# Performance work log

Hardware: AMD Instinct MI355X
Metric: run time of the kernel (lower is better)

Reference implementation:

```python
import math
import jax, jax.numpy as jnp
from jax import lax

D_MODEL = 2048
BATCH = 32
SEQ = 256
DEPTH = 4
DEC_BATCH = 2
DEC_SEQ = 1024

GRID_W = 64
N_MIXERS = 2
N_GDN = (DEPTH + 1) // 2
N_POOL = DEPTH // 2
GDN_HEADS = 16
GDN_DK = 128
GDN_DV = 128
GDN_QK = GDN_HEADS * GDN_DK
GDN_VW = GDN_HEADS * GDN_DV
GDN_PROJ = 2 * GDN_QK + 2 * GDN_VW + 4 * GDN_HEADS
CONV_K = 5
CONV_PAD = CONV_K // 2
CHUNK = 64
POOL_WINDOWS = (2, 4, 8, 16)
POOL_GROUP = D_MODEL // len(POOL_WINDOWS)
D_FF = 128 * ((8 * D_MODEL // 3 + 127) // 128)
N_MOD = 9
RMS_EPS = 1e-6
L2_EPS = 1e-6
POS_BASE = 10000.0


def rmsnorm(x, g):
    xf = x.astype(jnp.float32)
    y = xf * lax.rsqrt(jnp.mean(xf * xf, axis=-1, keepdims=True) + RMS_EPS)
    return (y * g.astype(jnp.float32)).astype(x.dtype)


def mod_norm(x, mod, s, g):
    return rmsnorm(x, g) * (1 + mod[:, :, 3 * s + 1]) + mod[:, :, 3 * s]


def grid_pos_embed(n_tok, dtype):
    rows = n_tok // GRID_W
    idx = jnp.arange(rows * GRID_W)
    r = (idx // GRID_W).astype(jnp.float32)
    col = (idx % GRID_W).astype(jnp.float32)
    n_freq = D_MODEL // 4
    freqs = jnp.exp(-math.log(POS_BASE) * jnp.arange(n_freq, dtype=jnp.float32) / n_freq)
    ar = r[:, None] * freqs
    ac = col[:, None] * freqs
    return jnp.concatenate([jnp.sin(ar), jnp.cos(ar), jnp.sin(ac), jnp.cos(ac)], axis=-1).astype(dtype)


def swiglu(h, w_in, w_out):
    gu = jnp.einsum('btd,df->btf', h, w_in)
    gate, up = jnp.split(gu, 2, axis=-1)
    return jnp.einsum('btf,fd->btd', jax.nn.silu(gate) * up, w_out)


def centred_short_conv(u, w):
    t = u.shape[1]
    up = jnp.pad(u, ((0, 0), (CONV_PAD, CONV_PAD), (0, 0)))
    acc = up[:, 0:t] * w[0]
    for j in range(1, CONV_K):
        acc = acc + up[:, j:j + t] * w[j]
    return jax.nn.silu(acc)


def l2norm(x):
    return x * lax.rsqrt(jnp.sum(x * x, axis=-1, keepdims=True) + L2_EPS)


def gated_delta_chunked(q, k, v, g, beta, s0):
    b, t, h, _ = q.shape
    dv = v.shape[-1]
    n = t // CHUNK

    def blk(a):
        a = a.reshape((b, n, CHUNK, h) + a.shape[3:])
        return jnp.moveaxis(a, 3, 1)

    q, k, v, g, beta = blk(q), blk(k), blk(v), blk(g), blk(beta)
    gam = jnp.cumsum(g, axis=-1)
    diff = gam[..., :, None] - gam[..., None, :]
    idx = jnp.arange(CHUNK)
    incl = idx[:, None] >= idx[None, :]
    strict = idx[:, None] > idx[None, :]
    dec_incl = jnp.exp(jnp.where(incl, diff, -jnp.inf))
    dec_strict = jnp.where(strict, dec_incl, 0.0)
    a_kk = beta[..., None] * jnp.einsum('bhncd,bhnsd->bhncs', k, k) * dec_strict
    rhs_w = k * (beta * jnp.exp(gam))[..., None]
    rhs_u = v * beta[..., None]
    w_mat = lax.linalg.triangular_solve(a_kk, rhs_w, left_side=True, lower=True, unit_diagonal=True)
    u_mat = lax.linalg.triangular_solve(a_kk, rhs_u, left_side=True, lower=True, unit_diagonal=True)
    a_qk = jnp.einsum('bhncd,bhnsd->bhncs', q, k) * dec_incl
    q_g = q * jnp.exp(gam)[..., None]
    k_d = k * jnp.exp(gam[..., -1:] - gam)[..., None]
    c_dec = jnp.exp(gam[..., -1])
    xs = tuple(jnp.moveaxis(a, 2, 0) for a in (w_mat, u_mat, a_qk, q_g, k_d, c_dec))

    def step(s, inp):
        w_c, u_c, aqk_c, qg_c, kd_c, dec_c = inp
        v_new = u_c - jnp.einsum('bhcd,bhde->bhce', w_c, s)
        o_c = jnp.einsum('bhcd,bhde->bhce', qg_c, s) + jnp.einsum('bhcs,bhse->bhce', aqk_c, v_new)
        s = s * dec_c[..., None, None] + jnp.einsum('bhcd,bhce->bhde', kd_c, v_new)
        return s, o_c

    s_fin, o = lax.scan(step, s0, xs)
    o = jnp.transpose(o, (1, 0, 3, 2, 4)).reshape(b, t, h, dv)
    return o, s_fin


def gdn_mixer(h, s0, w_in, conv_w, a_log, dt_bias, norm_g, w_out):
    b, t, _ = h.shape
    f32 = jnp.float32
    proj = jnp.einsum('btd,dp->btp', h, w_in)
    qkv = centred_short_conv(proj[..., :2 * GDN_QK + GDN_VW], conv_w).astype(f32)
    q = l2norm(qkv[..., :GDN_QK].reshape(b, t, GDN_HEADS, GDN_DK)) * (GDN_DK ** -0.5)
    k = l2norm(qkv[..., GDN_QK:2 * GDN_QK].reshape(b, t, GDN_HEADS, GDN_DK))
    v = qkv[..., 2 * GDN_QK:].reshape(b, t, GDN_HEADS, GDN_DV)
    z = proj[..., 2 * GDN_QK + GDN_VW:2 * GDN_QK + 2 * GDN_VW].astype(f32).reshape(b, t, GDN_HEADS, GDN_DV)
    ab = proj[..., 2 * GDN_QK + 2 * GDN_VW:].astype(f32).reshape(b, t, 2, 2, GDN_HEADS)
    g = -jnp.exp(a_log.astype(f32)) * jax.nn.softplus(ab[..., 0, :] + dt_bias.astype(f32))
    beta = jax.nn.sigmoid(ab[..., 1, :])
    s0 = s0.astype(f32)
    o_f, s_f = gated_delta_chunked(q, k, v, g[:, :, 0], beta[:, :, 0], s0[:, 0])
    fl = lambda a: jnp.flip(a, axis=1)
    o_b, s_b = gated_delta_chunked(fl(q), fl(k), fl(v), fl(g[:, :, 1]), fl(beta[:, :, 1]), s0[:, 1])
    o = o_f + fl(o_b)
    o = o * lax.rsqrt(jnp.mean(o * o, axis=-1, keepdims=True) + RMS_EPS) * norm_g.astype(f32) * jax.nn.silu(z)
    out = jnp.einsum('btv,vd->btd', o.reshape(b, t, GDN_VW).astype(h.dtype), w_out)
    return out, jnp.stack([s_f, s_b], axis=1)


def pool_mixer(h, w, scale):
    b, t, _ = h.shape
    hf = h.astype(jnp.float32)
    cs = jnp.concatenate([jnp.zeros((b, 1, D_MODEL), jnp.float32), jnp.cumsum(hf, axis=1)], axis=1)
    pos = jnp.arange(t)
    outs = []
    for gi, win in enumerate(POOL_WINDOWS):
        lo = jnp.maximum(pos - win // 2, 0)
        hi = jnp.minimum(pos + win - win // 2, t)
        sl = slice(gi * POOL_GROUP, (gi + 1) * POOL_GROUP)
        csg = cs[..., sl]
        mean = (jnp.take(csg, hi, axis=1) - jnp.take(csg, lo, axis=1)) / (hi - lo).astype(jnp.float32)[None, :, None]
        outs.append(jnp.einsum('btc,cd->btd', (mean - hf[..., sl]).astype(h.dtype), w[gi]))
    return jnp.concatenate(outs, axis=-1) * scale


def setup_inputs(seed: int = 0) -> dict:
    key = jax.random.key(seed)
    ks = jax.random.split(key, 24)
    nrm = lambda k, shape, s: jax.random.normal(k, shape, jnp.float32) * s
    dt = jnp.exp(jax.random.uniform(ks[13], (N_GDN, 2, GDN_HEADS), jnp.float32, math.log(0.001), math.log(0.1)))
    return {
        'x_prompt': nrm(ks[0], (BATCH, SEQ, D_MODEL), 1.0),
        'x_sample': nrm(ks[1], (DEC_BATCH, DEC_SEQ, D_MODEL), 1.0),
        'state_gdn': nrm(ks[2], (DEC_BATCH, N_GDN, 2, GDN_HEADS, GDN_DK, GDN_DV), 0.5),
        'c': nrm(ks[3], (DEC_BATCH, D_MODEL), 1.0),
        'c_ctx': nrm(ks[4], (D_MODEL,), 1.0),
        'w_mod': nrm(ks[5], (DEPTH, D_MODEL, N_MOD * D_MODEL), 0.5 * D_MODEL ** -0.5),
        'b_mod': nrm(ks[6], (DEPTH, N_MOD * D_MODEL), 0.01),
        'norm_g': 1.0 + nrm(ks[7], (DEPTH, 3, D_MODEL), 0.02),
        'ffn_w_in': nrm(ks[8], (DEPTH, 2, D_MODEL, 2 * D_FF), D_MODEL ** -0.5),
        'ffn_w_out': nrm(ks[9], (DEPTH, 2, D_FF, D_MODEL), D_FF ** -0.5),
        'gdn_w_in': nrm(ks[10], (N_GDN, D_MODEL, GDN_PROJ), D_MODEL ** -0.5),
        'gdn_conv': nrm(ks[11], (N_GDN, CONV_K, 2 * GDN_QK + GDN_VW), CONV_K ** -0.5),
        'gdn_a_log': jnp.log(jax.random.uniform(ks[12], (N_GDN, 2, GDN_HEADS), jnp.float32, 1.0, 16.0)),
        'gdn_dt_bias': dt + jnp.log(-jnp.expm1(-dt)),
        'gdn_norm_g': 1.0 + nrm(ks[14], (N_GDN, GDN_DV), 0.02),
        'gdn_w_out': nrm(ks[15], (N_GDN, GDN_VW, D_MODEL), GDN_VW ** -0.5),
        'pool_w': nrm(ks[16], (N_POOL, len(POOL_WINDOWS), POOL_GROUP, POOL_GROUP), POOL_GROUP ** -0.5),
        'pool_scale': 1.0 + nrm(ks[17], (N_POOL, D_MODEL), 0.02),
        'final_g': 1.0 + nrm(ks[18], (D_MODEL,), 0.02),
    }


def reference(x_prompt, x_sample, state_gdn, c, c_ctx, w_mod, b_mod, norm_g, ffn_w_in, ffn_w_out,
              gdn_w_in, gdn_conv, gdn_a_log, gdn_dt_bias, gdn_norm_g, gdn_w_out, pool_w, pool_scale, final_g):
    xp = x_prompt
    xs = x_sample + grid_pos_embed(x_sample.shape[1], x_sample.dtype)[None]
    sc = jax.nn.silu(c)
    sctx = jax.nn.silu(c_ctx)[None]
    new_states = []
    for l in range(DEPTH):
        mp = (sctx @ w_mod[l] + b_mod[l]).reshape(1, 1, N_MOD, D_MODEL)
        ms = (sc @ w_mod[l] + b_mod[l]).reshape(-1, 1, N_MOD, D_MODEL)
        xp = xp + 0.5 * mp[:, :, 2] * swiglu(mod_norm(xp, mp, 0, norm_g[l, 0]), ffn_w_in[l, 0], ffn_w_out[l, 0])
        xs = xs + 0.5 * ms[:, :, 2] * swiglu(mod_norm(xs, ms, 0, norm_g[l, 0]), ffn_w_in[l, 0], ffn_w_out[l, 0])
        hp = mod_norm(xp, mp, 1, norm_g[l, 1])
        hs = mod_norm(xs, ms, 1, norm_g[l, 1])
        mi = l // N_MIXERS
        if l % N_MIXERS == 0:
            gw = (gdn_w_in[mi], gdn_conv[mi], gdn_a_log[mi], gdn_dt_bias[mi], gdn_norm_g[mi], gdn_w_out[mi])
            s_zero = jnp.zeros((xp.shape[0], 2, GDN_HEADS, GDN_DK, GDN_DV), jnp.float32)
            op, sp = gdn_mixer(hp, s_zero, *gw)
            os_, _ = gdn_mixer(hs, state_gdn[:, mi], *gw)
            new_states.append(sp)
        else:
            op = pool_mixer(hp, pool_w[mi], pool_scale[mi])
            os_ = pool_mixer(hs, pool_w[mi], pool_scale[mi])
        xp = xp + mp[:, :, 5] * op
        xs = xs + ms[:, :, 5] * os_
        xp = xp + 0.5 * mp[:, :, 8] * swiglu(mod_norm(xp, mp, 2, norm_g[l, 2]), ffn_w_in[l, 1], ffn_w_out[l, 1])
        xs = xs + 0.5 * ms[:, :, 8] * swiglu(mod_norm(xs, ms, 2, norm_g[l, 2]), ffn_w_in[l, 1], ffn_w_out[l, 1])
    y_prompt = rmsnorm(xp, final_g)
    y_sample = rmsnorm(xs, final_g)
    new_state_gdn = jnp.stack(new_states, axis=1).astype(state_gdn.dtype)
    return (y_prompt, y_sample, new_state_gdn)
```

## Files before the change

### kernel.hip

```cpp
#include <hip/hip_runtime.h>
#include <cstdio>
#include <cstdint>

#define GAS __attribute__((address_space(1)))
#define LAS __attribute__((address_space(3)))
typedef unsigned short bf16_t;
typedef short bf16x8 __attribute__((ext_vector_type(8)));
typedef short bf16x4 __attribute__((ext_vector_type(4)));
typedef float f32x4 __attribute__((ext_vector_type(4)));
typedef float f32x2 __attribute__((ext_vector_type(2)));
typedef unsigned u32x4 __attribute__((ext_vector_type(4)));
typedef unsigned u32x2 __attribute__((ext_vector_type(2)));

constexpr int D = 2048, NCTX = 8192, NLAT = 2048, MTOK = 10240, DEPTH = 4, DFF = 5504, NGU = 11008;
constexpr int NPROJ = 8256, NPROJ_PAD = 8448, NMOD = 9, NQKV = 6144, NMODC = NMOD * D;
constexpr int SEQ = 256, DSEQ = 1024, NB = 32, NDB = 2, HEADS = 16, DKV = 128, CHUNK = 64;
constexpr float RMS_EPS = 1e-6f, L2_EPS = 1e-6f;

constexpr size_t MiB = 1u << 20;
constexpr size_t WS_CTL = 0, CTL_ZERO_BYTES = 1 * MiB;
constexpr size_t WS_MODP = 1 * MiB;
constexpr size_t WS_MODS = 8 * MiB;
constexpr size_t WS_RSTD = 9 * MiB;
constexpr size_t WS_GG = 10 * MiB;
// ... 370 lines not shown
    }
}
__device__ __forceinline__ void prologue_b(const Frame& F_in, const Args& a) {
    OPAQUE_FRAME(F);
    const GAS float* pp = (const GAS float*)(a.ws + WS_MODP); GAS float* mo = (GAS float*)(a.ws + WS_MODS);
    for (int i = F.vcu * 512 + F.tid; i < 4 * 3 * NMODC; i += F.G * 512) {
        const int l = i / (3 * NMODC), n = i % NMODC; float s = a.b_mod[l * NMODC + n];
#pragma unroll
        for (int ks = 0; ks < 8; ++ks) s += pp[(size_t)ks * (4 * 3 * NMODC) + i];
        mo[i] = s;
    }
}

__device__ __forceinline__ void norm_phase(const Frame& F_in, const Args& a, const float* ng, const float* modbase  , int s) {
    OPAQUE_FRAME(F);
    const int gw = F.vcu * NWAVES + F.wave, NGW = F.G * NWAVES;
    const GAS f32x4* g4 = (const GAS f32x4*)ng + F.lane;
    for (int m = gw; m < MTOK; m += NGW) {
        const int grp = m < NCTX ? 0 : 1 + ((m - NCTX) >> 10);
        const GAS f32x4* xr = (const GAS f32x4*)(a.ws + WS_X) + (size_t)m * (D / 4) + F.lane;
        const GAS f32x4* sh = (const GAS f32x4*)((const GAS float*)modbase + (size_t)grp * NMODC + (3 * s) * D) + F.lane;
        const GAS f32x4* sc = sh + D / 4;
        f32x4 v[8]; float ss = 0.f;
#pragma unroll
        for (int j = 0; j < 8; ++j) { v[j] = xr[64 * j]; ss += (v[j].x * v[j].x + v[j].y * v[j].y) + (v[j].z * v[j].z + v[j].w * v[j].w); }
        const float r = 1.0f / sqrtf(wave_sum(ss) * (1.0f / D) + RMS_EPS);
        GAS u32x2* o = (GAS u32x2*)((GAS bf16_t*)(a.ws + WS_H) + (size_t)m * D) + F.lane;
#pragma unroll
        for (int j = 0; j < 8; ++j) { const f32x4 gg = g4[64 * j], s1 = sc[64 * j], s0 = sh[64 * j]; const f32x4 h = (v[j] * r * gg) * (s1 + 1.0f) + s0;
            u32x2 w; w.x = cvt_pk_bf16(h.x, h.y); w.y = cvt_pk_bf16(h.z, h.w); o[64 * j] = w; }
    }
}
__device__ __forceinline__ void final_phase(const Frame& F_in, const Args& a) {
    OPAQUE_FRAME(F);
    const int gw = F.vcu * NWAVES + F.wave, NGW = F.G * NWAVES;
    const GAS f32x4* g4 = (const GAS f32x4*)a.final_g + F.lane;
    for (int m = gw; m < MTOK; m += NGW) {
        const GAS f32x4* xr = (const GAS f32x4*)(a.ws + WS_X) + (size_t)m * (D / 4) + F.lane;
        f32x4 v[8]; float ss = 0.f;
#pragma unroll
        for (int j = 0; j < 8; ++j) { v[j] = xr[64 * j]; ss += (v[j].x * v[j].x + v[j].y * v[j].y) + (v[j].z * v[j].z + v[j].w * v[j].w); }
        const float r = 1.0f / sqrtf(wave_sum(ss) * (1.0f / D) + RMS_EPS);
        GAS f32x4* o = (GAS f32x4*)a.out + (size_t)m * (D / 4) + F.lane;
#pragma unroll
        for (int j = 0; j < 8; ++j) o[64 * j] = v[j] * r * g4[64 * j];
    }
}
__device__ __forceinline__ void rstd_phase(const Frame& F_in, const Args& a) {
    OPAQUE_FRAME(F);
    const int gw = F.vcu * NWAVES + F.wave, NGW = F.G * NWAVES;
    for (int m = gw; m < MTOK; m += NGW) {
        const GAS f32x4* xr = (const GAS f32x4*)(a.ws + WS_X) + (size_t)m * (D / 4) + F.lane;
        float ss = 0.f;
#pragma unroll
        for (int j = 0; j < 8; ++j) { const f32x4 v = xr[64 * j]; ss += (v.x * v.x + v.y * v.y) + (v.z * v.z + v.w * v.w); }
        const float r = 1.0f / sqrtf(wave_sum(ss) * (1.0f / D) + RMS_EPS);
        if (F.lane == 0) __hip_atomic_store((GAS float*)(a.ws + WS_RSTD) + m, r, __ATOMIC_RELAXED, __HIP_MEMORY_SCOPE_AGENT);
    }
}
__device__ __forceinline__ void pool_pre_phase(const Frame& F_in, const Args& a, const float* ng, const float* modbase) {
    OPAQUE_FRAME(F);
    const GAS float* X = (const GAS float*)(a.ws + WS_X); const GAS float* RS = (const GAS float*)(a.ws + WS_RSTD);
    for (int task = F.vcu * 512 + F.tid; task < 640 * 512; task += F.G * 512) {
        const int seg = task >> 9, cq = task & 511, r0 = seg * 16, col = cq * 4, gi = cq >> 7, half = 1 << gi;
        const int s0 = r0 < NCTX ? (r0 & ~(SEQ - 1)) : NCTX + ((r0 - NCTX) & ~(DSEQ - 1));
        const int s1 = s0 + (r0 < NCTX ? SEQ : DSEQ);
        const int grp = r0 < NCTX ? 0 : 1 + ((r0 - NCTX) >> 10);
        const f32x4 gs = *(const GAS f32x4*)((const GAS float*)ng + col) * (*(const GAS f32x4*)((const GAS float*)modbase + (size_t)grp * NMODC + 4 * D + col) + 1.0f);
        int lo = r0 - half; if (lo < s0) lo = s0; int hi = r0 + half; if (hi > s1) hi = s1;
        f32x4 sum = {0.f, 0.f, 0.f, 0.f};
        for (int r = lo; r < hi; ++r) sum += *(const GAS f32x4*)(X + (size_t)r * D + col) * RS[r];
        for (int t = r0; t < r0 + 16; ++t) {
            const f32x4 own = *(const GAS f32x4*)(X + (size_t)t * D + col) * RS[t];
            const float inv = 1.0f / (float)(hi - lo);
            const f32x4 o = gs * (sum * inv - own);
            u32x2 w; w.x = cvt_pk_bf16(o.x, o.y); w.y = cvt_pk_bf16(o.z, o.w);
            *(GAS u32x2*)((GAS bf16_t*)(a.ws + WS_H) + (size_t)t * D + col) = w;
            if (t + half < s1) { sum += *(const GAS f32x4*)(X + (size_t)(t + half) * D + col) * RS[t + half]; ++hi; }
            if (t - half >= s0) { sum -= *(const GAS f32x4*)(X + (size_t)(t - half) * D + col) * RS[t - half]; ++lo; }
        }
    }
}

__device__ __forceinline__ void gdn_prep_phase(const Frame& F_in, const Args& a, int mi) {
    OPAQUE_FRAME(F);
    const GAS bf16_t* P = (const GAS bf16_t*)(a.ws + WS_P); GAS bf16_t* Q = (GAS bf16_t*)(a.ws + WS_QKV);
    const int ch8 = F.tid & 15, rr = F.tid >> 4;
    for (int unit = F.vcu; unit < 160 * 16; unit += F.G) {
        const int blk = unit >> 4, h = unit & 15, r0 = blk * 64;
        const int s0 = r0 < NCTX ? (r0 & ~(SEQ - 1)) : NCTX + ((r0 - NCTX) & ~(DSEQ - 1));
        const int s1 = s0 + (r0 < NCTX ? SEQ : DSEQ);
        if (F.tid < 128) {
            const int c = F.tid & 63, dir = F.tid >> 6, tok = r0 + c;
            const GAS float* ab = (const GAS float*)(a.ws + WS_AB) + (size_t)tok * 64 + dir * 32 + h;
            const float xa = ab[0] + a.gdn_dt_bias[(mi * 2 + dir) * 16 + h], xb = ab[16];
            const float sp = (xa > 20.f) ? xa : log1pf(expf(xa));
            const float g = -expf(a.gdn_a_log[(mi * 2 + dir) * 16 + h]) * sp;
            const float be = 1.0f / (1.0f + expf(-xb));
            __hip_atomic_store((GAS float*)(a.ws + WS_GG) + ((size_t)dir * MTOK + tok) * 16 + h, g, __ATOMIC_RELAXED, __HIP_MEMORY_SCOPE_AGENT);
            __hip_atomic_store((GAS float*)(a.ws + WS_GB) + ((size_t)dir * MTOK + tok) * 16 + h, be, __ATOMIC_RELAXED, __HIP_MEMORY_SCOPE_AGENT);
        }
#pragma unroll 1
        for (int ten = 0; ten < 3; ++ten) {
            const int chan = ten * D + h * DKV + ch8 * 8;
            float w[5][8];
#pragma unroll
            for (int j = 0; j < 5; ++j) { const GAS f32x4* wp = (const GAS f32x4*)((const GAS float*)a.gdn_conv + ((size_t)mi * 5 + j) * NQKV + chan); const f32x4 w0 = wp[0], w1 = wp[1];
                w[j][0] = w0.x; w[j][1] = w0.y; w[j][2] = w0.z; w[j][3] = w0.w; w[j][4] = w1.x; w[j][5] = w1.y; w[j][6] = w1.z; w[j][7] = w1.w; }
#pragma unroll
            for (int ps = 0; ps < 2; ++ps) {
                const int tok = r0 + rr + 32 * ps;
                float acc[8] = {0.f, 0.f, 0.f, 0.f, 0.f, 0.f, 0.f, 0.f};
#pragma unroll
                for (int j = 0; j < 5; ++j) { const int t = tok + j - 2;
                    u32x4 u = {0u, 0u, 0u, 0u}; if (t >= s0 && t < s1) u = *(const GAS u32x4*)(P + (size_t)t * 8192 + chan);
                    acc[0] = fmaf(bf_lo(u.x), w[j][0], acc[0]); acc[1] = fmaf(bf_hi(u.x), w[j][1], acc[1]); acc[2] = fmaf(bf_lo(u.y), w[j][2], acc[2]); acc[3] = fmaf(bf_hi(u.y), w[j][3], acc[3]);
                    acc[4] = fmaf(bf_lo(u.z), w[j][4], acc[4]); acc[5] = fmaf(bf_hi(u.z), w[j][5], acc[5]); acc[6] = fmaf(bf_lo(u.w), w[j][6], acc[6]); acc[7] = fmaf(bf_hi(u.w), w[j][7], acc[7]); }
                float ss = 0.f;
#pragma unroll
                for (int i = 0; i < 8; ++i) { acc[i] = silu_f(acc[i]); ss += acc[i] * acc[i]; }
                if (ten < 2) {
                    ss += __shfl_xor(ss, 1); ss += __shfl_xor(ss, 2); ss += __shfl_xor(ss, 4); ss += __shfl_xor(ss, 8);
                    float sc = 1.0f / sqrtf(ss + L2_EPS); if (ten == 0) sc *= 0.08838834764831845f;
#pragma unroll
                    for (int i = 0; i < 8; ++i) acc[i] *= sc;
                }
                u32x4 o; o.x = cvt_pk_bf16(acc[0], acc[1]); o.y = cvt_pk_bf16(acc[2], acc[3]); o.z = cvt_pk_bf16(acc[4], acc[5]); o.w = cvt_pk_bf16(acc[6], acc[7]);
                *(GAS u32x4*)(Q + (size_t)tok * NQKV + chan) = o;
            }
        }
    }
}
__device__ __forceinline__ void gdn_post_phase(const Frame& F_in, const Args& a, int mi) {
    OPAQUE_FRAME(F);
    const int gw = F.vcu * NWAVES + F.wave, NGW = F.G * NWAVES;
    const GAS float* O0 = (const GAS float*)(a.ws + WS_O); const GAS float* O1 = O0 + (size_t)MTOK * D;
    for (int m = gw; m < MTOK; m += NGW) {
#pragma unroll
        for (int j = 0; j < 8; ++j) {
            const int e0 = 4 * (F.lane + 64 * j);
            const f32x4 o = *(const GAS f32x4*)(O0 + (size_t)m * D + e0) + *(const GAS f32x4*)(O1 + (size_t)m * D + e0);
            float ss = (o.x * o.x + o.y * o.y) + (o.z * o.z + o.w * o.w);
            ss += __shfl_xor(ss, 1); ss += __shfl_xor(ss, 2); ss += __shfl_xor(ss, 4); ss += __shfl_xor(ss, 8); ss += __shfl_xor(ss, 16);
            const float r = 1.0f / sqrtf(ss * (1.0f / DKV) + RMS_EPS);
            const f32x4 ng = *(const GAS f32x4*)((const GAS float*)a.gdn_norm_g + mi * DKV + (e0 & 127));
            const u32x2 zz = *(const GAS u32x2*)((const GAS bf16_t*)(a.ws + WS_P) + (size_t)m * 8192 + NQKV + e0);
            f32x4 v = o * r * ng; v.x *= silu_f(bf_lo(zz.x)); v.y *= silu_f(bf_hi(zz.x)); v.z *= silu_f(bf_lo(zz.y)); v.w *= silu_f(bf_hi(zz.y));
            u32x2 w; w.x = cvt_pk_bf16(v.x, v.y); w.y = cvt_pk_bf16(v.z, v.w);
            *(GAS u32x2*)((GAS bf16_t*)(a.ws + WS_H) + (size_t)m * D + e0) = w;
        }
    }
}

constexpr int SC_Z = 0, SC_Q = 34816, SC_K = 52224, SC_V = 69632, SC_AKK = 88064, SC_TW = 106496, SC_TU = 115712, SC_AQK = 124928, SC_WN = 134144, SC_G = 151552;
__device__ __forceinline__ int off256(int row, int cb) { return row * 272 + cb; }
__device__ __forceinline__ int off128(int row, int cb) { return row * 144 + cb; }
__device__ __forceinline__ bf16x8 ldf256(LAS unsigned char* base, int row0, int ks, int fr, int fq) { return *(const LAS bf16x8*)(base + off256(row0 + fr, 64 * ks + 16 * fq)); }
__device__ __forceinline__ bf16x8 ldf128(LAS unsigned char* base, int row0, int ks, int fr, int fq) { return *(const LAS bf16x8*)(base + off128(row0 + fr, 64 * ks + 16 * fq)); }
__device__ __forceinline__ bf16x8 ldtr256(LAS unsigned char* base, int n0, int ks, int fr, int fq) {
    const int q = fr >> 2, p = fr & 3, r = 32 * ks + 8 * fq + q, cb = 2 * (n0 + 4 * p);
    const bf16x4 lo = __builtin_amdgcn_ds_read_tr16_b64_v4i16((LAS bf16x4*)(base + off256(r, cb)));
    const bf16x4 hi = __builtin_amdgcn_ds_read_tr16_b64_v4i16((LAS bf16x4*)(base + off256(r + 4, cb)));
    return __builtin_shufflevector(lo, hi, 0, 1, 2, 3, 4, 5, 6, 7);
}
#define MFMA16(a, b, c) __builtin_amdgcn_mfma_f32_16x16x32_bf16(a, b, c, 0, 0, 0)

__device__ __forceinline__ void scan_item(const Frame& F, const Args& a, int mi, int islat, int b, int h, int dir) {
    LAS unsigned char* L = F.lds;
    const int w = F.wave; int lane = F.lane; asm volatile("" : "+v"(lane)); const int fr = lane & 15, fq = lane >> 4;
    const int T = islat ? DSEQ : SEQ, t0 = islat ? NCTX + b * DSEQ : b * SEQ, nchunk = T / CHUNK;
    LAS float* gam = (LAS float*)(L + SC_G); LAS float* bet = gam + 64; LAS float* eg = gam + 128; LAS float* edl = gam + 192;
    const GAS bf16_t* Qc = (const GAS bf16_t*)(a.ws + WS_QKV);
    GAS float* Og = (GAS float*)(a.ws + WS_O) + (size_t)dir * MTOK * D;
    f32x4 accz[8];
    if (islat) {
        const GAS float* sp = (const GAS float*)a.state_gdn + ((((size_t)b * 2 + mi) * 2 + dir) * 16 + h) * (DKV * DKV);
#pragma unroll
        for (int dkt = 0; dkt < 8; ++dkt)
#pragma unroll
            for (int r = 0; r < 4; ++r) accz[dkt][r] = sp[(size_t)(16 * dkt + 4 * fq + r) * DKV + 16 * w + fr];
    } else {
#pragma unroll
        for (int dkt = 0; dkt < 8; ++dkt) accz[dkt] = (f32x4){0.f, 0.f, 0.f, 0.f};
    }
#pragma unroll
    for (int dkt = 0; dkt < 8; ++dkt) { u32x2 z; z.x = cvt_pk_bf16(accz[dkt][0], accz[dkt][1]); z.y = cvt_pk_bf16(accz[dkt][2], accz[dkt][3]);
        *(LAS u32x2*)(L + SC_Z + off256(16 * w + fr, 2 * (16 * dkt + 4 * fq))) = z; }

    for (int n = 0; n < nchunk; ++n) {
        LAS unsigned char *bZ = L + SC_Z, *bQ = L + SC_Q, *bK = L + SC_K, *bV = L + SC_V, *bAKK = L + SC_AKK, *bTW = L + SC_TW, *bTU = L + SC_TU, *bAQK = L + SC_AQK, *bWN = L + SC_WN;
        asm volatile("" : "+v"(bZ), "+v"(bQ), "+v"(bK), "+v"(bV), "+v"(bAKK), "+v"(bTW), "+v"(bTU), "+v"(bAQK), "+v"(bWN));
        if (w == 0) {
            const int tok = dir ? t0 + T - 1 - (64 * n + lane) : t0 + 64 * n + lane;
            const float g = ((const GAS float*)(a.ws + WS_GG))[((size_t)dir * MTOK + tok) * 16 + h];
            const float be = ((const GAS float*)(a.ws + WS_GB))[((size_t)dir * MTOK + tok) * 16 + h];
            float cs = g;
#pragma unroll
            for (int o = 1; o < 64; o <<= 1) { const float t = __shfl_up(cs, o); if (lane >= o) cs += t; }
            const float last = __shfl(cs, 63);
            gam[lane] = cs; bet[lane] = be; eg[lane] = fast_exp(cs); edl[lane] = fast_exp(last - cs);
        }
        {
            const int ch8 = F.tid & 15, rr = F.tid >> 4;
#pragma unroll
            for (int ps = 0; ps < 2; ++ps) {
                const int c = rr + 32 * ps; const int tok = dir ? t0 + T - 1 - (64 * n + c) : t0 + 64 * n + c;
                const GAS bf16_t* src = Qc + (size_t)tok * NQKV + h * DKV + ch8 * 8;
                const u32x4 q = *(const GAS u32x4*)src, k = *(const GAS u32x4*)(src + D), v = *(const GAS u32x4*)(src + 2 * D);
                const int o = off256(c, ch8 * 16);
                *(LAS u32x4*)(bQ + o) = q; *(LAS u32x4*)(bK + o) = k; *(LAS u32x4*)(bV + o) = v;
            }
        }
        __syncthreads();
        {
            const int tsel = w >> 2, st = w & 3;
            bf16x8 af[4];
#pragma unroll
            for (int ks = 0; ks < 4; ++ks) af[ks] = ldf256(bK, 16 * st, ks, fr, fq);
            LAS unsigned char* Bsrc = tsel ? bQ : bK;
#pragma unroll
            for (int ct = 0; ct < 4; ++ct) {
                f32x4 acc = {0.f, 0.f, 0.f, 0.f};
                if (ct >= st) {
#pragma unroll
                    for (int ks = 0; ks < 4; ++ks) acc = MFMA16(af[ks], ldf256(Bsrc, 16 * ct, ks, fr, fq), acc);
                }
                const int c = 16 * ct + fr, s0 = 16 * st + 4 * fq;
                const float gc = gam[c], bc = bet[c];
                f32x4 o;
#pragma unroll
                for (int r = 0; r < 4; ++r) { const int s = s0 + r; const float e = fast_exp(gc - gam[s]);
                    o[r] = tsel ? ((c >= s) ? acc[r] * e : 0.f) : ((c > s) ? bc * acc[r] * e : 0.f); }
                if (tsel) { u32x2 wv; wv.x = cvt_pk_bf16(o[0], o[1]); wv.y = cvt_pk_bf16(o[2], o[3]); *(LAS u32x2*)(bAQK + off128(c, 2 * s0)) = wv; }
                else *(LAS f32x4*)(bAKK + c * 256 + s0 * 4) = o;
            }
        }
        __syncthreads();
        if (w == 0) {
            float t[64];
#pragma unroll
            for (int c = 0; c < 64; ++c) {
                float a0 = -*(const LAS float*)(bAKK + c * 256 + lane * 4), a1 = 0.f, a2 = 0.f, a3 = 0.f;
#pragma unroll
                for (int s4 = 0; s4 < c; s4 += 4) {
                    const f32x4 av = *(const LAS f32x4*)(bAKK + c * 256 + s4 * 4);
                    a0 = fmaf(-av.x, t[s4], a0);
                    if (s4 + 1 < c) a1 = fmaf(-av.y, t[s4 + 1], a1);
                    if (s4 + 2 < c) a2 = fmaf(-av.z, t[s4 + 2], a2);
                    if (s4 + 3 < c) a3 = fmaf(-av.w, t[s4 + 3], a3);
                }
                t[c] = (a0 + a1) + (a2 + a3);
            }
            const float fu = bet[lane], fw = fu * eg[lane];
#pragma unroll
            for (int c = 0; c < 64; ++c) {
                *(LAS bf16_t*)(bTW + off128(c, 2 * lane)) = (bf16_t)(cvt_pk_bf16(t[c] * fw, 0.f) & 0xffffu);
                *(LAS bf16_t*)(bTU + off128(c, 2 * lane)) = (bf16_t)(cvt_pk_bf16(t[c] * fu, 0.f) & 0xffffu);
            }
            *(LAS bf16_t*)(bTW + off128(lane, 2 * lane)) = (bf16_t)(cvt_pk_bf16(fw, 0.f) & 0xffffu);
            *(LAS bf16_t*)(bTU + off128(lane, 2 * lane)) = (bf16_t)(cvt_pk_bf16(fu, 0.f) & 0xffffu);
        }
        __syncthreads();
        f32x4 accu[4];
        {
            bf16x8 kt[2], vt[2];
#pragma unroll
            for (int ks = 0; ks < 2; ++ks) { kt[ks] = ldtr256(bK, 16 * w, ks, fr, fq); vt[ks] = ldtr256(bV, 16 * w, ks, fr, fq); }
#pragma unroll
            for (int ct = 0; ct < 4; ++ct) {
                f32x4 aw = {0.f, 0.f, 0.f, 0.f}; accu[ct] = (f32x4){0.f, 0.f, 0.f, 0.f};
#pragma unroll
                for (int ks = 0; ks < 2; ++ks) { aw = MFMA16(kt[ks], ldf128(bTW, 16 * ct, ks, fr, fq), aw); accu[ct] = MFMA16(ldf128(bTU, 16 * ct, ks, fr, fq), vt[ks], accu[ct]); }
                u32x2 wv; wv.x = cvt_pk_bf16(-aw[0], -aw[1]); wv.y = cvt_pk_bf16(-aw[2], -aw[3]);
                *(LAS u32x2*)(bWN + off256(16 * ct + fr, 2 * (16 * w + 4 * fq))) = wv;
            }
        }
        __syncthreads();
        {
            bf16x8 zf[4];
#pragma unroll
            for (int ks = 0; ks < 4; ++ks) zf[ks] = ldf256(bZ, 16 * w, ks, fr, fq);
#pragma unroll
            for (int ct = 0; ct < 4; ++ct) {
#pragma unroll
                for (int ks = 0; ks < 4; ++ks) accu[ct] = MFMA16(ldf256(bWN, 16 * ct, ks, fr, fq), zf[ks], accu[ct]);
                const int c0 = 16 * ct + 4 * fq, dv = 16 * w + fr;
                u32x2 v1, v2; v1.x = cvt_pk_bf16(accu[ct][0], accu[ct][1]); v1.y = cvt_pk_bf16(accu[ct][2], accu[ct][3]);
                v2.x = cvt_pk_bf16(accu[ct][0] * edl[c0], accu[ct][1] * edl[c0 + 1]); v2.y = cvt_pk_bf16(accu[ct][2] * edl[c0 + 2], accu[ct][3] * edl[c0 + 3]);
                *(LAS u32x2*)(bV + off128(dv, 2 * c0)) = v1; *(LAS u32x2*)(bAKK + off128(dv, 2 * c0)) = v2;
            }
            bf16x8 vf[2], vd[2];
#pragma unroll
            for (int ks = 0; ks < 2; ++ks) { vf[ks] = ldf128(bV, 16 * w, ks, fr, fq); vd[ks] = ldf128(bAKK, 16 * w, ks, fr, fq); }
#pragma unroll
            for (int ct = 0; ct < 4; ++ct) {
                f32x4 ao = {0.f, 0.f, 0.f, 0.f};
#pragma unroll
                for (int ks = 0; ks < 4; ++ks) ao = MFMA16(zf[ks], ldf256(bQ, 16 * ct, ks, fr, fq), ao);
                const int c = 16 * ct + fr; ao = ao * eg[c];
#pragma unroll
                for (int ks = 0; ks < 2; ++ks) ao = MFMA16(vf[ks], ldf128(bAQK, 16 * ct, ks, fr, fq), ao);
                const int tok = dir ? t0 + T - 1 - (64 * n + c) : t0 + 64 * n + c;
                *(GAS f32x4*)(Og + (size_t)tok * D + h * DKV + 16 * w + 4 * fq) = ao;
            }
            const float cdec = eg[63];
#pragma unroll
            for (int dkt = 0; dkt < 8; ++dkt) {
                accz[dkt] = accz[dkt] * cdec;
#pragma unroll
                for (int ks = 0; ks < 2; ++ks) accz[dkt] = MFMA16(ldtr256(bK, 16 * dkt, ks, fr, fq), vd[ks], accz[dkt]);
                u32x2 z; z.x = cvt_pk_bf16(accz[dkt][0], accz[dkt][1]); z.y = cvt_pk_bf16(accz[dkt][2], accz[dkt][3]);
                *(LAS u32x2*)(bZ + off256(16 * w + fr, 2 * (16 * dkt + 4 * fq))) = z;
            }
        }
        __syncthreads();
    }
    if (!islat) {
        GAS float* sp = (GAS float*)a.out + (size_t)MTOK * D + ((((size_t)b * 2 + mi) * 2 + dir) * 16 + h) * (DKV * DKV);
#pragma unroll
        for (int dkt = 0; dkt < 8; ++dkt)
#pragma unroll
            for (int r = 0; r < 4; ++r) sp[(size_t)(16 * dkt + 4 * fq + r) * DKV + 16 * w + fr] = accz[dkt][r];
    }
}
__device__ __forceinline__ void gdn_scan_phase(const Frame& F, const Args& a, int mi) {
    const int c = F.vcu;
    const int nit = (F.G == 256) ? (c < 64 ? 2 : 5) : (64 + 1024 - c + F.G - 1) / F.G;
    for (int j = 0; j < nit; ++j) {
        int i;
        if (F.G == 256) i = (c < 64) ? (j == 0 ? c : 64 + c) : 64 + 64 + (c - 64) * 5 + j; else i = c + j * F.G;
        const int islat = i < 64; const int q = islat ? i : i - 64;
        scan_item(F, a, mi, islat, q >> 5, (q >> 1) & 15, q & 1);
    }
}

__global__ void __launch_bounds__(NWAVES * 64, 2) fwd_kernel(Args a) {
    extern __shared__ __attribute__((aligned(16))) unsigned char lds_raw[];
    Frame F;
    F.lds = (LAS unsigned char*)lds_raw;
    F.tid = threadIdx.x; F.lane = F.tid & 63; F.wave = __builtin_amdgcn_readfirstlane(F.tid >> 6);
    F.G = gridDim.x; { const int bx = blockIdx.x; F.vcu = (F.G % 8 == 0) ? (bx % 8) * (F.G / 8) + bx / 8 : bx; }
    volatile LAS unsigned* MISC = (volatile LAS unsigned*)(F.lds + MISC_OFF);
    for (int u = F.tid; u < (LDS_BYTES - MISC_OFF) / 4; u += NWAVES * 64) MISC[u] = 0u;
    __syncthreads();
    unsigned char* ws = a.ws;
    XcdBarrier bar = xcd_barrier_post((unsigned*)(ws + WS_CTL) + 4096, MISC + 8);
#define GRID_BAR() xcd_barrier(bar)
    const float* mods = (const float*)(ws + WS_MODS);

    prologue_a(F, a);
    GRID_BAR();
    prologue_b(F, a);
    GRID_BAR();

    for (int l = 0; l < DEPTH; ++l) {
        const float* modl = mods + (size_t)l * 3 * NMODC;
        const int mi = l >> 1;
        norm_phase(F, a, a.norm_g + (size_t)(l * 3 + 0) * D, modl, 0);
        GRID_BAR();
        { pg8::Gemm g{(const bf16_t*)(ws + WS_H), (const bf16_t*)(ws + WS_BT1 + (size_t)(l * 2 + 0) * SZ_BT1), D, D, D};
          pg8::StaticOrder S; S.init(MTOK / 256, NGU / 256, F.G, (int)blockIdx.x, 0);
          pg8::EpiSwiGLU E{(bf16_t*)(ws + WS_ACT)};
          pg8::gemm_phase<pg8::EpiSwiGLU>(F.lds, g, S, E); }
        GRID_BAR();
        { pg8::Gemm g{(const bf16_t*)(ws + WS_ACT), (const bf16_t*)(ws + WS_BT2 + (size_t)(l * 2 + 0) * SZ_BT2), DFF, DFF, DFF};
          pg8::StaticOrder S; S.init(MTOK / 256, D / 256, F.G, (int)blockIdx.x, 0);
          pg8::EpiResid E{(float*)(ws + WS_X), modl + 2 * D, nullptr, 0.5f};
          pg8::gemm_phase<pg8::EpiResid>(F.lds, g, S, E); }
        GRID_BAR();
        if ((l & 1) == 0) {
            norm_phase(F, a, a.norm_g + (size_t)(l * 3 + 1) * D, modl, 1);
            GRID_BAR();
            { pg8::Gemm g{(const bf16_t*)(ws + WS_H), (const bf16_t*)(ws + WS_BTG + (size_t)mi * SZ_BTG), D, D, D};
              pg8::StaticOrder S; S.init(MTOK / 256, NPROJ_PAD / 256, F.G, (int)blockIdx.x, 0);
              pg8::EpiProj E{(bf16_t*)(ws + WS_P), (float*)(ws + WS_AB)};
              pg8::gemm_phase<pg8::EpiProj>(F.lds, g, S, E); }
            GRID_BAR();
            gdn_prep_phase(F, a, mi);
            GRID_BAR();
            gdn_scan_phase(F, a, mi);
            GRID_BAR();
            gdn_post_phase(F, a, mi);
            GRID_BAR();
            { pg8::Gemm g{(const bf16_t*)(ws + WS_H), (const bf16_t*)(ws + WS_BTO + (size_t)mi * SZ_BTO), D, D, D};
              pg8::StaticOrder S; S.init(MTOK / 256, D / 256, F.G, (int)blockIdx.x, 0);
              pg8::EpiResid E{(float*)(ws + WS_X), modl + 5 * D, nullptr, 1.0f};
              pg8::gemm_phase<pg8::EpiResid>(F.lds, g, S, E); }
            GRID_BAR();
        } else {
            rstd_phase(F, a);
            GRID_BAR();
            pool_pre_phase(F, a, a.norm_g + (size_t)(l * 3 + 1) * D, modl);
            GRID_BAR();
            { pg8::Gemm g{(const bf16_t*)(ws + WS_H), (const bf16_t*)(ws + WS_BTP + (size_t)mi * SZ_BTP), D, 512, 512};
              pg8::StaticOrder S; S.init(MTOK / 256, D / 256, F.G, (int)blockIdx.x, 1);
              pg8::EpiResid E{(float*)(ws + WS_X), modl + 5 * D, a.pool_scale + (size_t)mi * D, 1.0f};
              pg8::gemm_phase<pg8::EpiResid>(F.lds, g, S, E); }
            GRID_BAR();
        }
        norm_phase(F, a, a.norm_g + (size_t)(l * 3 + 2) * D, modl, 2);
        GRID_BAR();
        { pg8::Gemm g{(const bf16_t*)(ws + WS_H), (const bf16_t*)(ws + WS_BT1 + (size_t)(l * 2 + 1) * SZ_BT1), D, D, D};
          pg8::StaticOrder S; S.init(MTOK / 256, NGU / 256, F.G, (int)blockIdx.x, 0);
          pg8::EpiSwiGLU E{(bf16_t*)(ws + WS_ACT)};
          pg8::gemm_phase<pg8::EpiSwiGLU>(F.lds, g, S, E); }
        GRID_BAR();
        { pg8::Gemm g{(const bf16_t*)(ws + WS_ACT), (const bf16_t*)(ws + WS_BT2 + (size_t)(l * 2 + 1) * SZ_BT2), DFF, DFF, DFF};
          pg8::StaticOrder S; S.init(MTOK / 256, D / 256, F.G, (int)blockIdx.x, 0);
          pg8::EpiResid E{(float*)(ws + WS_X), modl + 8 * D, nullptr, 0.5f};
          pg8::gemm_phase<pg8::EpiResid>(F.lds, g, S, E); }
        GRID_BAR();
    }
    final_phase(F, a);
}

extern "C" void kernel_launch(void* const* d_in, const int* in_sizes, int n_in, void* d_out, int out_size, void* d_ws, size_t ws_size, hipStream_t stream) {
    static int grid = 0;
    if (grid == 0) {
        if (n_in != 19 || ws_size < WS_END) { fprintf(stderr, "kernel_launch: unexpected n_in %d or ws_size %zu (need %zu)\n", n_in, ws_size, (size_t)WS_END); grid = -1; return; }
        int dev = 0, cus = 0, per_cu = 0;
        if (hipGetDevice(&dev) != hipSuccess || hipDeviceGetAttribute(&cus, hipDeviceAttributeMultiprocessorCount, dev) != hipSuccess) { grid = -1; return; }
        if (hipFuncSetAttribute((const void*)fwd_kernel, hipFuncAttributeMaxDynamicSharedMemorySize, LDS_BYTES) != hipSuccess) { fprintf(stderr, "kernel_launch: hipFuncSetAttribute failed\n"); grid = -1; return; }
        if (hipOccupancyMaxActiveBlocksPerMultiprocessor(&per_cu, (const void*)fwd_kernel, NWAVES * 64, LDS_BYTES) != hipSuccess || per_cu < 1) { fprintf(stderr, "kernel_launch: occupancy query says %d\n", per_cu); }
        (void)hipGetLastError();
        grid = cus;
    }
    if (grid < 0) return;
    (void)hipMemsetAsync((char*)d_ws + WS_CTL, 0, CTL_ZERO_BYTES, stream);
    Args a{};
    a.x_prompt = (const float*)d_in[0]; a.x_sample = (const float*)d_in[1]; a.state_gdn = (const float*)d_in[2]; a.c = (const float*)d_in[3]; a.c_ctx = (const float*)d_in[4];
    a.w_mod = (const float*)d_in[5]; a.b_mod = (const float*)d_in[6]; a.norm_g = (const float*)d_in[7]; a.ffn_w_in = (const float*)d_in[8]; a.ffn_w_out = (const float*)d_in[9];
    a.gdn_w_in = (const float*)d_in[10]; a.gdn_conv = (const float*)d_in[11]; a.gdn_a_log = (const float*)d_in[12]; a.gdn_dt_bias = (const float*)d_in[13]; a.gdn_norm_g = (const float*)d_in[14]; a.gdn_w_out = (const float*)d_in[15];
    a.pool_w = (const float*)d_in[16]; a.pool_scale = (const float*)d_in[17]; a.final_g = (const float*)d_in[18];
    a.out = (float*)d_out; a.ws = (unsigned char*)d_ws;
    hipLaunchKernelGGL(fwd_kernel, dim3(grid), dim3(NWAVES * 64), LDS_BYTES, stream, a);
}
```

Measured before the change: 8.241 ms.

## Blocked MFMA triangular inverse and prefetched chunk loads in DeltaNet scan

New measurement: 7.738 ms. 1.06x faster.

```diff
diff --git a/kernel.hip b/kernel.hip
--- a/kernel.hip
+++ b/kernel.hip
@@ -546,7 +546,7 @@
     }
 }
 
-constexpr int SC_Z = 0, SC_Q = 34816, SC_K = 52224, SC_V = 69632, SC_AKK = 88064, SC_TW = 106496, SC_TU = 115712, SC_AQK = 124928, SC_WN = 134144, SC_G = 151552;
+constexpr int SC_Z = 0, SC_Q = 34816, SC_K = 52224, SC_V = 69632, SC_AKK = 88064, SC_TW = 106496, SC_TU = 115712, SC_AQK = 124928, SC_WN = 134144, SC_G = 151552, SC_XS = 153600;
 __device__ __forceinline__ int off256(int row, int cb) { return row * 272 + cb; }
 __device__ __forceinline__ int off128(int row, int cb) { return row * 144 + cb; }
 __device__ __forceinline__ bf16x8 ldf256(LAS unsigned char* base, int row0, int ks, int fr, int fq) { return *(const LAS bf16x8*)(base + off256(row0 + fr, 64 * ks + 16 * fq)); }
@@ -561,12 +561,14 @@
 
 __device__ __forceinline__ void scan_item(const Frame& F, const Args& a, int mi, int islat, int b, int h, int dir) {
     LAS unsigned char* L = F.lds;
-    const int w = F.wave; int lane = F.lane; asm volatile("" : "+v"(lane)); const int fr = lane & 15, fq = lane >> 4;
+    const int w = F.wave; int lane0 = F.lane; int tid0 = F.tid; asm volatile("" : "+v"(lane0), "+v"(tid0));
     const int T = islat ? DSEQ : SEQ, t0 = islat ? NCTX + b * DSEQ : b * SEQ, nchunk = T / CHUNK;
-    LAS float* gam = (LAS float*)(L + SC_G); LAS float* bet = gam + 64; LAS float* eg = gam + 128; LAS float* edl = gam + 192;
     const GAS bf16_t* Qc = (const GAS bf16_t*)(a.ws + WS_QKV);
     GAS float* Og = (GAS float*)(a.ws + WS_O) + (size_t)dir * MTOK * D;
+    const GAS float* GGp = (const GAS float*)(a.ws + WS_GG) + (size_t)dir * MTOK * 16 + h;
+    const GAS float* GBp = (const GAS float*)(a.ws + WS_GB) + (size_t)dir * MTOK * 16 + h;
     f32x4 accz[8];
+    { const int fr = lane0 & 15, fq = lane0 >> 4;
     if (islat) {
         const GAS float* sp = (const GAS float*)a.state_gdn + ((((size_t)b * 2 + mi) * 2 + dir) * 16 + h) * (DKV * DKV);
 #pragma unroll
@@ -579,33 +581,32 @@
     }
 #pragma unroll
     for (int dkt = 0; dkt < 8; ++dkt) { u32x2 z; z.x = cvt_pk_bf16(accz[dkt][0], accz[dkt][1]); z.y = cvt_pk_bf16(accz[dkt][2], accz[dkt][3]);
-        *(LAS u32x2*)(L + SC_Z + off256(16 * w + fr, 2 * (16 * dkt + 4 * fq))) = z; }
+        *(LAS u32x2*)(L + SC_Z + off256(16 * w + fr, 2 * (16 * dkt + 4 * fq))) = z; } }
+    u32x4 pq[2], pk[2], pv[2]; float pg = 0.f, pb = 0.f;
+#define SCAN_PREFETCH(nn) do { _Pragma("unroll") for (int ps = 0; ps < 2; ++ps) { const int c_ = rr + 32 * ps; const int tok_ = dir ? t0 + T - 1 - (64 * (nn) + c_) : t0 + 64 * (nn) + c_; \
+            const GAS bf16_t* src_ = Qc + (size_t)tok_ * NQKV + h * DKV + ch8 * 8; pq[ps] = *(const GAS u32x4*)src_; pk[ps] = *(const GAS u32x4*)(src_ + D); pv[ps] = *(const GAS u32x4*)(src_ + 2 * D); } \
+        if (w == 0) { const int tok_ = dir ? t0 + T - 1 - (64 * (nn) + lane) : t0 + 64 * (nn) + lane; pg = GGp[(size_t)tok_ * 16]; pb = GBp[(size_t)tok_ * 16]; } } while (0)
+    { const int lane = lane0, ch8 = tid0 & 15, rr = tid0 >> 4; SCAN_PREFETCH(0); }
 
     for (int n = 0; n < nchunk; ++n) {
-        LAS unsigned char *bZ = L + SC_Z, *bQ = L + SC_Q, *bK = L + SC_K, *bV = L + SC_V, *bAKK = L + SC_AKK, *bTW = L + SC_TW, *bTU = L + SC_TU, *bAQK = L + SC_AQK, *bWN = L + SC_WN;
-        asm volatile("" : "+v"(bZ), "+v"(bQ), "+v"(bK), "+v"(bV), "+v"(bAKK), "+v"(bTW), "+v"(bTU), "+v"(bAQK), "+v"(bWN));
+        LAS unsigned char *bZ = L + SC_Z, *bQ = L + SC_Q, *bK = L + SC_K, *bV = L + SC_V, *bAKK = L + SC_AKK, *bAQK = L + SC_AQK, *bWN = L + SC_WN, *bXS = L + SC_XS, *bG = L + SC_G;
+        int lane = lane0, tid = tid0;
+        asm volatile("" : "+v"(bZ), "+v"(bQ), "+v"(bK), "+v"(bV), "+v"(bAKK), "+v"(bAQK), "+v"(bWN), "+v"(bXS), "+v"(bG), "+v"(lane), "+v"(tid));
+        const int fr = lane & 15, fq = lane >> 4, ch8 = tid & 15, rr = tid >> 4;
+        LAS float* gam = (LAS float*)bG; LAS float* bet = gam + 64; LAS float* eg = gam + 128; LAS float* edl = gam + 192; LAS float* fwv = gam + 256; LAS float* fuv = gam + 320;
         if (w == 0) {
-            const int tok = dir ? t0 + T - 1 - (64 * n + lane) : t0 + 64 * n + lane;
-            const float g = ((const GAS float*)(a.ws + WS_GG))[((size_t)dir * MTOK + tok) * 16 + h];
-            const float be = ((const GAS float*)(a.ws + WS_GB))[((size_t)dir * MTOK + tok) * 16 + h];
-            float cs = g;
+            float cs = pg;
 #pragma unroll
             for (int o = 1; o < 64; o <<= 1) { const float t = __shfl_up(cs, o); if (lane >= o) cs += t; }
             const float last = __shfl(cs, 63);
-            gam[lane] = cs; bet[lane] = be; eg[lane] = fast_exp(cs); edl[lane] = fast_exp(last - cs);
-        }
-        {
-            const int ch8 = F.tid & 15, rr = F.tid >> 4;
-#pragma unroll
-            for (int ps = 0; ps < 2; ++ps) {
-                const int c = rr + 32 * ps; const int tok = dir ? t0 + T - 1 - (64 * n + c) : t0 + 64 * n + c;
-                const GAS bf16_t* src = Qc + (size_t)tok * NQKV + h * DKV + ch8 * 8;
-                const u32x4 q = *(const GAS u32x4*)src, k = *(const GAS u32x4*)(src + D), v = *(const GAS u32x4*)(src + 2 * D);
-                const int o = off256(c, ch8 * 16);
-                *(LAS u32x4*)(bQ + o) = q; *(LAS u32x4*)(bK + o) = k; *(LAS u32x4*)(bV + o) = v;
-            }
-        }
+            const float e = fast_exp(cs);
+            gam[lane] = cs; bet[lane] = pb; eg[lane] = e; edl[lane] = fast_exp(last - cs); fwv[lane] = pb * e; fuv[lane] = pb;
+        }
+#pragma unroll
+        for (int ps = 0; ps < 2; ++ps) { const int o = off256(rr + 32 * ps, ch8 * 16);
+            *(LAS u32x4*)(bQ + o) = pq[ps]; *(LAS u32x4*)(bK + o) = pk[ps]; *(LAS u32x4*)(bV + o) = pv[ps]; }
         __syncthreads();
+        if (n + 1 < nchunk) SCAN_PREFETCH(n + 1);
         {
             const int tsel = w >> 2, st = w & 3;
             bf16x8 af[4];
@@ -631,28 +632,69 @@
         }
         __syncthreads();
         if (w == 0) {
-            float t[64];
-#pragma unroll
-            for (int c = 0; c < 64; ++c) {
-                float a0 = -*(const LAS float*)(bAKK + c * 256 + lane * 4), a1 = 0.f, a2 = 0.f, a3 = 0.f;
-#pragma unroll
-                for (int s4 = 0; s4 < c; s4 += 4) {
-                    const f32x4 av = *(const LAS f32x4*)(bAKK + c * 256 + s4 * 4);
-                    a0 = fmaf(-av.x, t[s4], a0);
-                    if (s4 + 1 < c) a1 = fmaf(-av.y, t[s4 + 1], a1);
-                    if (s4 + 2 < c) a2 = fmaf(-av.z, t[s4 + 2], a2);
-                    if (s4 + 3 < c) a3 = fmaf(-av.w, t[s4 + 3], a3);
-                }
-                t[c] = (a0 + a1) + (a2 + a3);
-            }
-            const float fu = bet[lane], fw = fu * eg[lane];
-#pragma unroll
-            for (int c = 0; c < 64; ++c) {
-                *(LAS bf16_t*)(bTW + off128(c, 2 * lane)) = (bf16_t)(cvt_pk_bf16(t[c] * fw, 0.f) & 0xffffu);
-                *(LAS bf16_t*)(bTU + off128(c, 2 * lane)) = (bf16_t)(cvt_pk_bf16(t[c] * fu, 0.f) & 0xffffu);
-            }
-            *(LAS bf16_t*)(bTW + off128(lane, 2 * lane)) = (bf16_t)(cvt_pk_bf16(fw, 0.f) & 0xffffu);
-            *(LAS bf16_t*)(bTU + off128(lane, 2 * lane)) = (bf16_t)(cvt_pk_bf16(fu, 0.f) & 0xffffu);
+            const int g = fq, j = fr;
+            {
+                LAS unsigned char* bb = bAKK + g * (16 * 256 + 64);
+                float t[16]; t[0] = 0.f;
+#define D1_BATCH(c_lo, c_hi) { f32x4 rv[16][4]; float aj[16]; \
+                    _Pragma("unroll") for (int c = c_lo; c < c_hi; ++c) { aj[c] = *(const LAS float*)(bb + c * 256 + j * 4); \
+                        _Pragma("unroll") for (int q = 0; q < 4; ++q) if (4 * q < c) rv[c][q] = *(const LAS f32x4*)(bb + c * 256 + q * 16); } \
+                    _Pragma("unroll") for (int c = c_lo; c < c_hi; ++c) { float a0 = -aj[c], a1 = 0.f; \
+                        _Pragma("unroll") for (int s = 0; s < c; ++s) { if (s & 1) a1 = fmaf(-rv[c][s >> 2][s & 3], t[s], a1); else a0 = fmaf(-rv[c][s >> 2][s & 3], t[s], a0); } \
+                        t[c] = a0 + a1; } \
+                    asm volatile("" : "+v"(t[c_hi - 1])); }
+                D1_BATCH(1, 6) D1_BATCH(6, 11) D1_BATCH(11, 16)
+#undef D1_BATCH
+#pragma unroll
+                for (int c = 0; c < 16; ++c) *(LAS float*)(bb + c * 256 + j * 4) = t[c];
+                *(LAS float*)(bb + j * 256 + j * 4) = 1.0f;
+            }
+#define TA(r_, c_) (*(const LAS float*)(bAKK + (r_) * 256 + (c_) * 4))
+#define XSA(r_, c_) (*(LAS float*)(bXS + (r_) * 128 + (c_) * 4))
+#define MF32(a_, b_, c_) __builtin_amdgcn_mfma_f32_16x16x4f32(a_, b_, c_, 0, 0, 0)
+            {
+                f32x4 x0 = {0.f, 0.f, 0.f, 0.f}, x1 = x0;
+#pragma unroll
+                for (int kk = 0; kk < 4; ++kk) { x0 = MF32(TA(16 + j, 4 * kk + g), TA(4 * kk + g, j), x0); x1 = MF32(TA(48 + j, 32 + 4 * kk + g), TA(32 + 4 * kk + g, 32 + j), x1); }
+#pragma unroll
+                for (int r = 0; r < 4; ++r) { XSA(4 * g + r, j) = x0[r]; XSA(16 + 4 * g + r, j) = x1[r]; }
+                f32x4 y0 = {0.f, 0.f, 0.f, 0.f}, y1 = y0;
+#pragma unroll
+                for (int kk = 0; kk < 4; ++kk) { y0 = MF32(TA(16 + j, 16 + 4 * kk + g), XSA(4 * kk + g, j), y0); y1 = MF32(TA(48 + j, 48 + 4 * kk + g), XSA(16 + 4 * kk + g, j), y1); }
+#pragma unroll
+                for (int r = 0; r < 4; ++r) { *(LAS float*)(bAKK + (16 + 4 * g + r) * 256 + j * 4) = -y0[r]; *(LAS float*)(bAKK + (48 + 4 * g + r) * 256 + (32 + j) * 4) = -y1[r]; }
+            }
+            {
+                f32x4 y[2][2];
+#pragma unroll
+                for (int rt = 0; rt < 2; ++rt)
+#pragma unroll
+                    for (int ct = 0; ct < 2; ++ct) { y[rt][ct] = (f32x4){0.f, 0.f, 0.f, 0.f};
+#pragma unroll
+                        for (int kk = 4 * ct; kk < 8; ++kk) y[rt][ct] = MF32(TA(32 + 16 * rt + j, 4 * kk + g), TA(4 * kk + g, 16 * ct + j), y[rt][ct]); }
+#pragma unroll
+                for (int rt = 0; rt < 2; ++rt)
+#pragma unroll
+                    for (int ct = 0; ct < 2; ++ct)
+#pragma unroll
+                        for (int r = 0; r < 4; ++r) XSA(16 * rt + 4 * g + r, 16 * ct + j) = y[rt][ct][r];
+                f32x4 z[2][2];
+#pragma unroll
+                for (int rt = 0; rt < 2; ++rt)
+#pragma unroll
+                    for (int ct = 0; ct < 2; ++ct) { z[rt][ct] = (f32x4){0.f, 0.f, 0.f, 0.f};
+#pragma unroll
+                        for (int kk = 0; kk < 4 * (rt + 1); ++kk) z[rt][ct] = MF32(TA(32 + 16 * rt + j, 32 + 4 * kk + g), XSA(4 * kk + g, 16 * ct + j), z[rt][ct]); }
+#pragma unroll
+                for (int rt = 0; rt < 2; ++rt)
+#pragma unroll
+                    for (int ct = 0; ct < 2; ++ct)
+#pragma unroll
+                        for (int r = 0; r < 4; ++r) *(LAS float*)(bAKK + (32 + 16 * rt + 4 * g + r) * 256 + (16 * ct + j) * 4) = -z[rt][ct][r];
+            }
+#undef TA
+#undef XSA
+#undef MF32
         }
         __syncthreads();
         f32x4 accu[4];
@@ -664,7 +706,15 @@
             for (int ct = 0; ct < 4; ++ct) {
                 f32x4 aw = {0.f, 0.f, 0.f, 0.f}; accu[ct] = (f32x4){0.f, 0.f, 0.f, 0.f};
 #pragma unroll
-                for (int ks = 0; ks < 2; ++ks) { aw = MFMA16(kt[ks], ldf128(bTW, 16 * ct, ks, fr, fq), aw); accu[ct] = MFMA16(ldf128(bTU, 16 * ct, ks, fr, fq), vt[ks], accu[ct]); }
+                for (int ks = 0; ks < 2; ++ks) {
+                    const LAS f32x4* tp = (const LAS f32x4*)(bAKK + (16 * ct + fr) * 256 + (32 * ks + 8 * fq) * 4);
+                    const f32x4 t0v = tp[0], t1v = tp[1];
+                    const LAS f32x4* fwp = (const LAS f32x4*)(fwv + 32 * ks + 8 * fq); const LAS f32x4* fup = (const LAS f32x4*)(fuv + 32 * ks + 8 * fq);
+                    const f32x4 w0 = t0v * fwp[0], w1 = t1v * fwp[1], u0 = t0v * fup[0], u1 = t1v * fup[1];
+                    u32x4 tw, tu; tw.x = cvt_pk_bf16(w0[0], w0[1]); tw.y = cvt_pk_bf16(w0[2], w0[3]); tw.z = cvt_pk_bf16(w1[0], w1[1]); tw.w = cvt_pk_bf16(w1[2], w1[3]);
+                    tu.x = cvt_pk_bf16(u0[0], u0[1]); tu.y = cvt_pk_bf16(u0[2], u0[3]); tu.z = cvt_pk_bf16(u1[0], u1[1]); tu.w = cvt_pk_bf16(u1[2], u1[3]);
+                    aw = MFMA16(kt[ks], __builtin_bit_cast(bf16x8, tw), aw); accu[ct] = MFMA16(__builtin_bit_cast(bf16x8, tu), vt[ks], accu[ct]);
+                }
                 u32x2 wv; wv.x = cvt_pk_bf16(-aw[0], -aw[1]); wv.y = cvt_pk_bf16(-aw[2], -aw[3]);
                 *(LAS u32x2*)(bWN + off256(16 * ct + fr, 2 * (16 * w + 4 * fq))) = wv;
             }
@@ -679,8 +729,9 @@
 #pragma unroll
                 for (int ks = 0; ks < 4; ++ks) accu[ct] = MFMA16(ldf256(bWN, 16 * ct, ks, fr, fq), zf[ks], accu[ct]);
                 const int c0 = 16 * ct + 4 * fq, dv = 16 * w + fr;
+                const f32x4 ed = *(const LAS f32x4*)(edl + c0);
                 u32x2 v1, v2; v1.x = cvt_pk_bf16(accu[ct][0], accu[ct][1]); v1.y = cvt_pk_bf16(accu[ct][2], accu[ct][3]);
-                v2.x = cvt_pk_bf16(accu[ct][0] * edl[c0], accu[ct][1] * edl[c0 + 1]); v2.y = cvt_pk_bf16(accu[ct][2] * edl[c0 + 2], accu[ct][3] * edl[c0 + 3]);
+                v2.x = cvt_pk_bf16(accu[ct][0] * ed[0], accu[ct][1] * ed[1]); v2.y = cvt_pk_bf16(accu[ct][2] * ed[2], accu[ct][3] * ed[3]);
                 *(LAS u32x2*)(bV + off128(dv, 2 * c0)) = v1; *(LAS u32x2*)(bAKK + off128(dv, 2 * c0)) = v2;
             }
             bf16x8 vf[2], vd[2];
@@ -709,7 +760,9 @@
         }
         __syncthreads();
     }
+#undef SCAN_PREFETCH
     if (!islat) {
+        const int fr = lane0 & 15, fq = lane0 >> 4;
         GAS float* sp = (GAS float*)a.out + (size_t)MTOK * D + ((((size_t)b * 2 + mi) * 2 + dir) * 16 + h) * (DKV * DKV);
 #pragma unroll
         for (int dkt = 0; dkt < 8; ++dkt)
```
